# Kernel tuning notes

Hardware: AMD Instinct MI355X
Metric: run time of the kernel (lower is better)

Reference implementation:

```python
"""Hybrid parallel-branch decoder layer (Griffin-style gated merge of three token mixers).

Inputs:
  x         (BATCH, SEQ, D_MODEL)  residual stream
  mem       (BATCH, MEM_LEN, D_MODEL) fixed memory tokens
  positions (BATCH, SEQ) int32 absolute positions used by rotary embeddings
  per-layer parameters stacked along a leading DEPTH axis
Output:
  (BATCH, SEQ, D_MODEL)

Per layer: h = RMSNorm(x); one combined input projection of h is partitioned into
  branch A: DSA sparse attention (lightweight ReLU indexer -> top-k key gather) + SiLU gate path
  branch B: multi-head latent attention (low-rank q / kv, decoupled rotary key) + SiLU gate path
  branch M: 4-head cross-attention into the memory tokens + SiLU gate path
  three per-channel sigmoid merge gates (one per branch)
Each branch output * silu(gate path) is projected to D_MODEL, the branches are merged by
their sigmoid gates, and one output projection returns to the residual stream.
"""
import jax, jax.numpy as jnp
from jax import lax
import numpy as np

D_MODEL = 1024
BATCH = 8
SEQ = 2048
DEPTH = 1

MEM_LEN = 256
ROPE_THETA = 500000.0
EPS = 1e-6
NEG = -1e30
Q_BLOCK = 128
N_BRANCH = 3
BRANCH_WIDTH = 512
A_HEADS = 8
A_HEAD_DIM = 64
A_ROT = A_HEAD_DIM // 4
IDX_HEADS = 8
IDX_DIM = 64
TOPK_MAX = 256
B_HEADS = 8
B_NOPE = 64
B_ROPE = 32
B_VDIM = 64
B_QK = B_NOPE + B_ROPE
B_Q_RANK = 384
B_KV_RANK = 256
M_HEADS = 4
M_HEAD_DIM = 128

SPLITS = (
    A_HEADS * A_HEAD_DIM,
    A_HEADS * A_HEAD_DIM,
    A_HEADS * A_HEAD_DIM,
    IDX_HEADS * IDX_DIM,
    IDX_DIM,
    IDX_HEADS,
    BRANCH_WIDTH,
    B_Q_RANK,
    B_KV_RANK,
    B_ROPE,
    BRANCH_WIDTH,
    M_HEADS * M_HEAD_DIM,
    BRANCH_WIDTH,
    N_BRANCH * D_MODEL,
)
D_IN = (4 * A_HEADS * A_HEAD_DIM + IDX_DIM + IDX_HEADS + BRANCH_WIDTH
        + B_Q_RANK + B_KV_RANK + B_ROPE + BRANCH_WIDTH
        + M_HEADS * M_HEAD_DIM + BRANCH_WIDTH + N_BRANCH * D_MODEL)


def rms_norm(x, g):
    xf = x.astype(jnp.float32)
    y = xf * lax.rsqrt(jnp.mean(xf * xf, axis=-1, keepdims=True) + EPS)
    return (y * g.astype(jnp.float32)).astype(x.dtype)


def rope_tables(positions, rot_dim):
    inv_freq = ROPE_THETA ** (-(jnp.arange(0, rot_dim, 2, dtype=jnp.float32) / rot_dim))
    ang = positions.astype(jnp.float32)[..., None] * inv_freq
    return jnp.cos(ang), jnp.sin(ang)


def rotate(x, cos, sin):
    half = x.shape[-1] // 2
    x1 = x[..., :half].astype(jnp.float32)
    x2 = x[..., half:].astype(jnp.float32)
    return jnp.concatenate([x1 * cos - x2 * sin, x2 * cos + x1 * sin], axis=-1).astype(x.dtype)


def partial_rope(x, cos, sin):
    rd = 2 * cos.shape[-1]
    return jnp.concatenate([rotate(x[..., :rd], cos, sin), x[..., rd:]], axis=-1)


def to_blocks(t, nb):
    b = t.shape[0]
    return jnp.moveaxis(t.reshape((b, nb, Q_BLOCK) + t.shape[2:]), 1, 0)


def from_blocks(t):
    t = jnp.moveaxis(t, 0, 1)
    return t.reshape((t.shape[0], t.shape[1] * t.shape[2]) + t.shape[3:])


def dsa_attention(q, k, v, qi, ki, wi):
    """q,k,v (B,S,H,D); qi (B,S,HI,DI); ki (B,S,DI); wi (B,S,HI). Causal top-k sparse attention."""
    b, s, h, d = q.shape
    nb = s // Q_BLOCK
    topk = min(TOPK_MAX, s // 4)
    key_pos = jnp.arange(s)
    ki_f = ki.astype(jnp.float32)
    scale = d ** -0.5

    def one_block(args):
        qb, qib, wib, start = args
        q_pos = start + jnp.arange(Q_BLOCK)
        causal = key_pos[None, :] <= q_pos[:, None]
        dots = jnp.einsum('bqhc,bsc->bhqs', qib.astype(jnp.float32), ki_f) * (IDX_DIM ** -0.5)
        index = jnp.einsum('bhqs,bqh->bqs', jax.nn.relu(dots),
                           wib.astype(jnp.float32) * (IDX_HEADS ** -0.5))
        index = jnp.where(causal[None], index, NEG)
        _, idx = lax.top_k(index, topk)
        valid = idx <= q_pos[None, :, None]
        k_sel = jax.vmap(lambda kb, ib: kb[ib])(k, idx)
        v_sel = jax.vmap(lambda vb, ib: vb[ib])(v, idx)
        sc = jnp.einsum('bqhd,bqkhd->bhqk', qb, k_sel).astype(jnp.float32) * scale
        sc = jnp.where(valid[:, None], sc, NEG)
        p = jax.nn.softmax(sc, axis=-1).astype(v.dtype)
        return jnp.einsum('bhqk,bqkhd->bqhd', p, v_sel)

    starts = jnp.arange(nb) * Q_BLOCK
    out = lax.map(one_block, (to_blocks(q, nb), to_blocks(qi, nb), to_blocks(wi, nb), starts))
    return from_blocks(out)


def causal_attention(q, k, v):
    """Dense causal attention swept over 128-query blocks. q,k (B,S,H,Dq); v (B,S,H,Dv)."""
    b, s, h, dq = q.shape
    nb = s // Q_BLOCK
    key_pos = jnp.arange(s)
    scale = dq ** -0.5

    def one_block(args):
        qb, start = args
        q_pos = start + jnp.arange(Q_BLOCK)
        sc = jnp.einsum('bqhd,bkhd->bhqk', qb, k).astype(jnp.float32) * scale
        sc = jnp.where((key_pos[None, :] <= q_pos[:, None])[None, None], sc, NEG)
        p = jax.nn.softmax(sc, axis=-1).astype(v.dtype)
        return jnp.einsum('bhqk,bkhd->bqhd', p, v)

    starts = jnp.arange(nb) * Q_BLOCK
    return from_blocks(lax.map(one_block, (to_blocks(q, nb), starts)))


def setup_inputs(seed: int = 0) -> dict:
    key = jax.random.key(seed)
    ks = jax.random.split(key, 24)
    f32 = jnp.float32

    def w(k, shape, fan_in):
        return jax.random.normal(k, shape, f32) * (fan_in ** -0.5)

    def gain(k, shape):
        return 1.0 + 0.02 * jax.random.normal(k, shape, f32)

    x = jax.random.normal(ks[0], (BATCH, SEQ, D_MODEL), f32)
    mem = jax.random.normal(ks[1], (BATCH, MEM_LEN, D_MODEL), f32)
    offsets = jax.random.randint(ks[2], (BATCH, 1), 0, 4096, dtype=jnp.int32)
    positions = offsets + jnp.arange(SEQ, dtype=jnp.int32)[None, :]
    return {
        "x": x,
        "mem": mem,
        "positions": positions,
        "g_norm": gain(ks[3], (DEPTH, D_MODEL)),
        "w_in": w(ks[4], (DEPTH, D_MODEL, D_IN), D_MODEL),
        "g_qn_a": gain(ks[5], (DEPTH, A_HEAD_DIM)),
        "g_kn_a": gain(ks[6], (DEPTH, A_HEAD_DIM)),
        "g_cq": gain(ks[7], (DEPTH, B_Q_RANK)),
        "g_ckv": gain(ks[8], (DEPTH, B_KV_RANK)),
        "w_uq": w(ks[9], (DEPTH, B_Q_RANK, B_HEADS * B_QK), B_Q_RANK),
        "w_ukv": w(ks[10], (DEPTH, B_KV_RANK, B_HEADS * (B_NOPE + B_VDIM)), B_KV_RANK),
        "g_qn_b": gain(ks[11], (DEPTH, B_QK)),
        "g_kn_b": gain(ks[12], (DEPTH, B_QK)),
        "g_mem": gain(ks[13], (DEPTH, D_MODEL)),
        "w_mem_kv": w(ks[14], (DEPTH, D_MODEL, 2 * M_HEADS * M_HEAD_DIM), D_MODEL),
        "g_qn_m": gain(ks[15], (DEPTH, M_HEAD_DIM)),
        "g_kn_m": gain(ks[16], (DEPTH, M_HEAD_DIM)),
        "w_branch": w(ks[17], (DEPTH, N_BRANCH, BRANCH_WIDTH, D_MODEL), BRANCH_WIDTH),
        "w_out": w(ks[18], (DEPTH, D_MODEL, D_MODEL), D_MODEL),
    }


def reference(x, mem, positions, g_norm, w_in, g_qn_a, g_kn_a, g_cq, g_ckv, w_uq, w_ukv,
              g_qn_b, g_kn_b, g_mem, w_mem_kv, g_qn_m, g_kn_m, w_branch, w_out):
    b, s, _ = x.shape
    m_len = mem.shape[1]
    cos_a, sin_a = rope_tables(positions, A_ROT)
    cos_b, sin_b = rope_tables(positions, B_ROPE)
    split_at = [int(o) for o in np.cumsum(SPLITS)[:-1]]

    for layer in range(DEPTH):
        h = rms_norm(x, g_norm[layer])
        proj = h @ w_in[layer]
        (q_a, k_a, v_a, q_i, k_i, w_i, z_a, c_q, c_kv, k_rope, z_b, q_m, z_m,
         gate_logits) = jnp.split(proj, split_at, axis=-1)

        q_a = partial_rope(rms_norm(q_a.reshape(b, s, A_HEADS, A_HEAD_DIM), g_qn_a[layer]),
                           cos_a[:, :, None], sin_a[:, :, None])
        k_a = partial_rope(rms_norm(k_a.reshape(b, s, A_HEADS, A_HEAD_DIM), g_kn_a[layer]),
                           cos_a[:, :, None], sin_a[:, :, None])
        v_a = v_a.reshape(b, s, A_HEADS, A_HEAD_DIM)
        q_i = partial_rope(q_i.reshape(b, s, IDX_HEADS, IDX_DIM), cos_a[:, :, None], sin_a[:, :, None])
        k_i = partial_rope(k_i, cos_a, sin_a)
        o_a = dsa_attention(q_a, k_a, v_a, q_i, k_i, w_i)

        q_b = (rms_norm(c_q, g_cq[layer]) @ w_uq[layer]).reshape(b, s, B_HEADS, B_QK)
        kv_b = (rms_norm(c_kv, g_ckv[layer]) @ w_ukv[layer]).reshape(b, s, B_HEADS, B_NOPE + B_VDIM)
        k_nope, v_b = kv_b[..., :B_NOPE], kv_b[..., B_NOPE:]
        k_b = jnp.concatenate(
            [k_nope, jnp.broadcast_to(k_rope[:, :, None, :], (b, s, B_HEADS, B_ROPE))], axis=-1)
        q_b = rms_norm(q_b, g_qn_b[layer])
        k_b = rms_norm(k_b, g_kn_b[layer])
        q_b = jnp.concatenate(
            [q_b[..., :B_NOPE], rotate(q_b[..., B_NOPE:], cos_b[:, :, None], sin_b[:, :, None])], axis=-1)
        k_b = jnp.concatenate(
            [k_b[..., :B_NOPE], rotate(k_b[..., B_NOPE:], cos_b[:, :, None], sin_b[:, :, None])], axis=-1)
        o_b = causal_attention(q_b, k_b, v_b)

        kv_m = (rms_norm(mem, g_mem[layer]) @ w_mem_kv[layer]).reshape(b, m_len, 2, M_HEADS, M_HEAD_DIM)
        k_m = rms_norm(kv_m[:, :, 0], g_kn_m[layer])
        v_m = kv_m[:, :, 1]
        q_m = rms_norm(q_m.reshape(b, s, M_HEADS, M_HEAD_DIM), g_qn_m[layer])
        sc_m = jnp.einsum('bqhd,bmhd->bhqm', q_m, k_m).astype(jnp.float32) * (M_HEAD_DIM ** -0.5)
        p_m = jax.nn.softmax(sc_m, axis=-1).astype(v_m.dtype)
        o_m = jnp.einsum('bhqm,bmhd->bqhd', p_m, v_m)

        ys = jnp.stack([
            o_a.reshape(b, s, BRANCH_WIDTH) * jax.nn.silu(z_a),
            o_b.reshape(b, s, BRANCH_WIDTH) * jax.nn.silu(z_b),
            o_m.reshape(b, s, BRANCH_WIDTH) * jax.nn.silu(z_m),
        ], axis=0)
        branch = jnp.einsum('nbsw,nwd->nbsd', ys, w_branch[layer])
        gates = jax.nn.sigmoid(
            gate_logits.reshape(b, s, N_BRANCH, D_MODEL).astype(jnp.float32)).astype(x.dtype)
        merged = jnp.einsum('bsnd,nbsd->bsd', gates, branch)
        x = x + merged @ w_out[layer]
    return x
```

## Files before the change

### kernel.hip

```cpp
#include <hip/hip_runtime.h>
#include <cstdio>
#include <cstdint>
namespace pg8 {
#define PG8_LAS __attribute__((address_space(3)))
typedef unsigned short bf16_t;
typedef short bf16x8 __attribute__((ext_vector_type(8)));
typedef float f32x4 __attribute__((ext_vector_type(4)));
typedef unsigned u32x4 __attribute__((ext_vector_type(4)));
constexpr int BM = 256, BK = 64, HALF = 128, HTB = HALF * BK * 2  , STAGE_BYTES = 8 * HTB, NXCD = 8, WGM = 8;

__host__ __device__ __forceinline__ int lds_byte(int r, int c) { const int st = (r >> 4) * 2 + (c >> 5), rr = r & 15, cc = c & 31, ob = rr * 64 + cc * 2; return st * 1024 + (ob ^ (((ob >> 9) & 1) << 5)); }
__host__ __device__ __forceinline__ void stage_rc(int b, int& R, int& C) { const int st = b / 1024, sb = b % 1024, swz = sb ^ (((sb >> 9) & 1) << 5); R = (st >> 1) * 16 + swz / 64; C = (st & 1) * 32 + (swz % 64) / 2; }
__host__ __device__ __forceinline__ int perm32(int rho) { const int n = rho >> 4, i = rho & 15; return 8 * (i >> 2) + 4 * n + (i & 3); }

struct Unit { int pm, pn; };
struct Gemm { const bf16_t* A; const bf16_t* Bt; int M, N, K, lda; };

struct StaticOrder {
    int nM, nN, nwg, G, c;
    __host__ __device__ void init(int M, int N, int G_, int c_) { nM = M / BM; nN = N / BM; nwg = nM * nN; G = G_; c = c_; }
    __host__ __device__ bool next(int i, Unit& u) const {
        const long L = (long)i * G + c; if (L >= nwg) return false;
        int wgid = (int)L; { const int q = nwg / NXCD, r = nwg % NXCD, xcd = wgid % NXCD, off = wgid / NXCD; wgid = (xcd < r ? xcd * (q + 1) : r * (q + 1) + (xcd - r) * q) + off; }
        const int nig = WGM * nN, gid = wgid / nig, fm = gid * WGM, gsz = (nM - fm) < WGM ? (nM - fm) : WGM;
        u.pm = fm + ((wgid % nig) % gsz); u.pn = (wgid % nig) / gsz; return true;
    }
    __device__ __forceinline__ void a_ready(const Unit&) const {}
    __device__ __forceinline__ void done(const Unit&) const {}
};

__device__ __forceinline__ unsigned cvt_pk_bf16(float lo, float hi) { unsigned r; asm volatile("v_cvt_pk_bf16_f32 %0, %1, %2" : "=v"(r) : "v"(lo), "v"(hi)); return r; }
typedef float f32x2 __attribute__((ext_vector_type(2)));
__device__ __forceinline__ f32x2 gelu_pk(f32x2 v) {
    const f32x2 av = __builtin_elementwise_abs(v), d = av * 0.2316418882f + 1.0f;
    f32x2 t; t.x = __builtin_amdgcn_rcpf(d.x); t.y = __builtin_amdgcn_rcpf(d.y);
    f32x2 q = t * 0.5307027145f + (-0.7265760135f); q = q * t + 0.7107068705f; q = q * t + (-0.142248368f); q = q * t + 0.127414796f; q = q * t;
    const f32x2 s = (v * v) * (-0.72134752044f);
    f32x2 e; e.x = __builtin_amdgcn_exp2f(s.x); e.y = __builtin_amdgcn_exp2f(s.y);
    const f32x2 m = v * (q * e), r = v - m;
    f32x2 o; o.x = v.x < 0.f ? m.x : r.x; o.y = v.y < 0.f ? m.y : r.y; return o;
}

template <int ACT  > struct EpiBf16 {
    static constexpr bool PERM = true, AFTER_DRAIN = false; static_assert(ACT == 0 || ACT == 1, "EpiBf16: ACT is 0 (none) or 1 (gelu_pk)");
    bf16_t* O; int ldc; const float* bias; int split_cols; size_t split_stride; float scale0;
    __device__ __forceinline__ void operator()(const f32x4 (&acc)[2][2][4][2], const Unit& u, int wr, int wc, int fr, int fq) const {
        const int row0 = u.pm * BM + wr * 64 + fr; int colt = u.pn * BM; bf16_t* base = O;
        float sc = 1.f; if (split_cols) { const int t = colt / split_cols; base += (size_t)t * split_stride; colt -= t * split_cols; if (t == 0) sc = scale0; }
        const int col0 = colt + wc * 32 + 8 * fq, bcol0 = u.pn * BM + wc * 32 + 8 * fq;
        f32x4 bv[2][2];
#pragma unroll
        for (int bj = 0; bj < 2; ++bj)
#pragma unroll
            for (int n = 0; n < 2; ++n) bv[bj][n] = bias ? *(const f32x4*)(bias + bcol0 + bj * HALF + 4 * n) : (f32x4){0.f, 0.f, 0.f, 0.f};
#pragma unroll
        for (int ai = 0; ai < 2; ++ai)
#pragma unroll
            for (int m = 0; m < 4; ++m) { bf16_t* rowp = base + (size_t)(row0 + ai * HALF + m * 16) * ldc + col0;
#pragma unroll
                for (int bj = 0; bj < 2; ++bj) { f32x4 v0 = acc[ai][bj][m][0] + bv[bj][0], v1 = acc[ai][bj][m][1] + bv[bj][1];
                    if (ACT == 1) { f32x2 a = gelu_pk((f32x2){v0[0], v0[1]}), b = gelu_pk((f32x2){v0[2], v0[3]}), c = gelu_pk((f32x2){v1[0], v1[1]}), d = gelu_pk((f32x2){v1[2], v1[3]});
                        v0 = (f32x4){a.x, a.y, b.x, b.y}; v1 = (f32x4){c.x, c.y, d.x, d.y}; }
                    v0 = v0 * sc; v1 = v1 * sc; u32x4 w; w.x = cvt_pk_bf16(v0[0], v0[1]); w.y = cvt_pk_bf16(v0[2], v0[3]); w.z = cvt_pk_bf16(v1[0], v1[1]); w.w = cvt_pk_bf16(v1[2], v1[3]);
                    *(u32x4*)(rowp + bj * HALF) = w; } }
    }
};
template <class Epi, class Sched, bool ALIGN_EPI = false, bool SP2 = false>
__device__ __forceinline__ void gemm_phase(PG8_LAS unsigned char* lds, const Gemm g, const Sched& S, const Epi& E) {
    int tid_ = threadIdx.x; asm volatile("" : "+v"(tid_));
    const int tid = tid_, wid = __builtin_amdgcn_readfirstlane(tid >> 6), lane = tid & 63, wr = wid >> 2, wc = wid & 3, fr = lane & 15, fq = lane >> 4;
    const int K = g.K, nt = K / BK;
    unsigned voffA[2], voffB[2];
#pragma unroll
    for (int i = 0; i < 2; ++i) { int R, C; stage_rc(tid * 16 + i * 8192, R, C); const int Rb = Epi::PERM ? ((R & ~31) + perm32(R & 31)) : R;
        voffA[i] = (unsigned)(R * g.lda + C) * 2u; voffB[i] = (unsigned)(Rb * K + C) * 2u; }
    const size_t kstep = (size_t)(BK * 2);
    const size_t hstepA = (size_t)HALF * g.lda * 2, hstepB = (size_t)HALF * K * 2;
    const size_t tstepA = 2 * hstepA, tstepB = 2 * hstepB;
    const unsigned ldsw = (unsigned)wid * 1024u;
    const int aoff = lds_byte(wr * 64 + fr, fq * 8), boff = lds_byte(wc * 32 + fr, fq * 8);
#define PG8_SA(b, h) (((b) * 2 + (h)) * HTB)
#define PG8_SB(b, h) ((4 + (b) * 2 + (h)) * HTB)
#define PG8_STAGE(bufoff, gbase, voff) do { _Pragma("unroll") for (int _i = 0; _i < 2; ++_i) \
        __builtin_amdgcn_global_load_lds((const unsigned*)((const char*)(gbase) + (voff)[_i]), (PG8_LAS unsigned*)(lds + (bufoff) + ldsw + _i * 8192), 16, 0, 0); } while (0)
#define PG8_LDA(dst, b, h) do { _Pragma("unroll") for (int m = 0; m < 4; ++m) _Pragma("unroll") for (int k = 0; k < 2; ++k) dst[m][k] = *(const PG8_LAS bf16x8*)(lds + PG8_SA(b, h) + aoff + m * 2048 + k * 1024); } while (0)
#define PG8_LDB(dst, b, h) do { _Pragma("unroll") for (int n = 0; n < 2; ++n) _Pragma("unroll") for (int k = 0; k < 2; ++k) dst[n][k] = *(const PG8_LAS bf16x8*)(lds + PG8_SB(b, h) + boff + n * 2048 + k * 1024); } while (0)
#define PG8_MMA(ai, bj, At, Bt) do { __builtin_amdgcn_s_setprio(1); _Pragma("unroll") for (int m = 0; m < 4; ++m) _Pragma("unroll") for (int n = 0; n < 2; ++n) _Pragma("unroll") for (int k = 0; k < 2; ++k) \
        acc[ai][bj][m][n] = __builtin_amdgcn_mfma_f32_16x16x32_bf16(Bt[n][k], At[m][k], acc[ai][bj][m][n], 0, 0, 0); __builtin_amdgcn_s_setprio(0); } while (0)
#define PG8_WAIT_V(n) asm volatile("s_waitcnt vmcnt(" #n ")" ::: "memory")
#define PG8_WAIT_L(n) asm volatile("s_waitcnt lgkmcnt(" #n ")" ::: "memory")
#define PG8_BAR __builtin_amdgcn_s_barrier()
#define PG8_SCHED __builtin_amdgcn_sched_barrier(0)
    Unit cur, nxt; int ui = 0;
    if (!S.next(0, cur)) return;
    f32x4 acc[2][2][4][2];
#pragma unroll
    for (int a = 0; a < 2; ++a)
#pragma unroll
        for (int b = 0; b < 2; ++b)
#pragma unroll
            for (int m = 0; m < 4; ++m)
#pragma unroll
                for (int n = 0; n < 2; ++n) acc[a][b][m][n] = (f32x4){0.f, 0.f, 0.f, 0.f};
    bf16x8 At[4][2], B0[2][2], B1[2][2];
    const char* cA = (const char*)g.A + (size_t)cur.pm * tstepA; const char* cB = (const char*)g.Bt + (size_t)cur.pn * tstepB;
    S.a_ready(cur);
    if constexpr (SP2) {
        PG8_STAGE(PG8_SB(0, 0), cB, voffB); PG8_STAGE(PG8_SB(0, 1), cB + hstepB, voffB); PG8_STAGE(PG8_SA(0, 0), cA, voffA); PG8_STAGE(PG8_SA(0, 1), cA + hstepA, voffA);
        if (wr == 1) PG8_BAR;
        PG8_WAIT_V(2); PG8_BAR;
        PG8_STAGE(PG8_SB(1, 0), cB + kstep, voffB); PG8_STAGE(PG8_SA(1, 0), cA + kstep, voffA); PG8_STAGE(PG8_SB(1, 1), cB + hstepB + kstep, voffB);
        PG8_WAIT_V(6); PG8_BAR;
    } else {
        PG8_STAGE(PG8_SB(0, 0), cB, voffB); PG8_STAGE(PG8_SA(0, 0), cA, voffA); PG8_STAGE(PG8_SB(0, 1), cB + hstepB, voffB); PG8_STAGE(PG8_SA(0, 1), cA + hstepA, voffA);
        if (wr == 1) PG8_BAR;
        PG8_WAIT_V(4); PG8_BAR;
        PG8_STAGE(PG8_SB(1, 0), cB + kstep, voffB); PG8_STAGE(PG8_SA(1, 0), cA + kstep, voffA); PG8_STAGE(PG8_SB(1, 1), cB + hstepB + kstep, voffB);
        PG8_WAIT_V(6); PG8_BAR;
    }
    for (;;) {
        const bool has_next = S.next(ui + 1, nxt);
        const char* nA = has_next ? (const char*)g.A + (size_t)nxt.pm * tstepA : cA; const char* nB = has_next ? (const char*)g.Bt + (size_t)nxt.pn * tstepB : cB;
        for (int t = 0; t < nt; t += 2) {
            const bool last = (t == nt - 2);
            const char* a1 = cA + (size_t)(t + 1) * kstep;
            const char* a2 = last ? nA : cA + (size_t)(t + 2) * kstep; const char* b2 = last ? nB : cB + (size_t)(t + 2) * kstep;
            const char* a3 = a2 + kstep; const char* b3 = b2 + kstep;
            if (last && has_next) S.a_ready(nxt);
            if constexpr (SP2) {
            PG8_LDB(B0, 0, 0); PG8_LDB(B1, 0, 1); PG8_SCHED; PG8_LDA(At, 0, 0); PG8_STAGE(PG8_SA(1, 1), a1 + hstepA, voffA);
            PG8_WAIT_V(8); PG8_WAIT_L(0); PG8_BAR; PG8_MMA(0, 0, At, B0); PG8_MMA(0, 1, At, B1); PG8_BAR; PG8_SCHED;
            PG8_LDA(At, 0, 1); PG8_STAGE(PG8_SB(0, 0), b2, voffB); PG8_STAGE(PG8_SB(0, 1), b2 + hstepB, voffB); PG8_STAGE(PG8_SA(0, 0), a2, voffA);
            PG8_WAIT_V(8); PG8_WAIT_L(0); PG8_BAR; PG8_MMA(1, 0, At, B0); PG8_MMA(1, 1, At, B1); PG8_BAR; PG8_SCHED;
            PG8_LDB(B0, 1, 0); PG8_LDB(B1, 1, 1); PG8_SCHED; PG8_LDA(At, 1, 0); PG8_STAGE(PG8_SA(0, 1), a2 + hstepA, voffA);
            PG8_WAIT_V(8); PG8_WAIT_L(0); PG8_BAR; PG8_MMA(0, 0, At, B0); PG8_MMA(0, 1, At, B1); PG8_BAR; PG8_SCHED;
            PG8_LDA(At, 1, 1); PG8_STAGE(PG8_SB(1, 0), b3, voffB); PG8_STAGE(PG8_SB(1, 1), b3 + hstepB, voffB); PG8_STAGE(PG8_SA(1, 0), a3, voffA);
            PG8_WAIT_V(8); PG8_WAIT_L(0); PG8_BAR; PG8_MMA(1, 0, At, B0); PG8_MMA(1, 1, At, B1); PG8_BAR; PG8_SCHED;
            } else {
            PG8_LDB(B0, 0, 0); PG8_SCHED; PG8_LDA(At, 0, 0); PG8_STAGE(PG8_SA(1, 1), a1 + hstepA, voffA);
            PG8_WAIT_L(8); PG8_BAR; PG8_WAIT_L(0); PG8_MMA(0, 0, At, B0); PG8_BAR; PG8_SCHED;
            PG8_LDB(B1, 0, 1); PG8_STAGE(PG8_SB(0, 0), b2, voffB);
            PG8_BAR; PG8_WAIT_L(0); PG8_MMA(0, 1, At, B1); PG8_BAR;
            PG8_LDA(At, 0, 1); PG8_STAGE(PG8_SA(0, 0), a2, voffA);
            PG8_BAR; PG8_WAIT_L(0); PG8_MMA(1, 0, At, B0); PG8_BAR; PG8_SCHED;
            PG8_STAGE(PG8_SB(0, 1), b2 + hstepB, voffB);
            PG8_WAIT_V(6); PG8_BAR; PG8_MMA(1, 1, At, B1); PG8_BAR;
            PG8_LDB(B0, 1, 0); PG8_SCHED; PG8_LDA(At, 1, 0); PG8_STAGE(PG8_SA(0, 1), a2 + hstepA, voffA);
            PG8_WAIT_L(8); PG8_BAR; PG8_WAIT_L(0); PG8_MMA(0, 0, At, B0); PG8_BAR; PG8_SCHED;
            PG8_LDB(B1, 1, 1); PG8_STAGE(PG8_SB(1, 0), b3, voffB);
            PG8_BAR; PG8_WAIT_L(0); PG8_MMA(0, 1, At, B1); PG8_BAR;
            PG8_LDA(At, 1, 1); PG8_STAGE(PG8_SA(1, 0), a3, voffA);
            PG8_BAR; PG8_WAIT_L(0); PG8_MMA(1, 0, At, B0); PG8_BAR; PG8_SCHED;
            PG8_STAGE(PG8_SB(1, 1), b3 + hstepB, voffB);
            PG8_WAIT_V(6); PG8_BAR; PG8_MMA(1, 1, At, B1); PG8_BAR;
            }
        }
        if constexpr (ALIGN_EPI) { if (wr == 0) PG8_BAR; }
        if constexpr (!Epi::AFTER_DRAIN) { E(acc, cur, wr, wc, fr, fq); S.done(cur); }
        if (!has_next) break;
#pragma unroll
        for (int a = 0; a < 2; ++a)
#pragma unroll
            for (int b = 0; b < 2; ++b)
#pragma unroll
                for (int m = 0; m < 4; ++m)
#pragma unroll
                    for (int n = 0; n < 2; ++n) acc[a][b][m][n] = (f32x4){0.f, 0.f, 0.f, 0.f};
        cur = nxt; cA = nA; cB = nB; ++ui;
        if constexpr (ALIGN_EPI) { if (wr == 1) PG8_BAR; }
    }
    PG8_WAIT_V(0);
    if constexpr (!ALIGN_EPI) { if (wr == 0) PG8_BAR; }
    PG8_BAR;
    if constexpr (Epi::AFTER_DRAIN) { E.fused(acc, cur, wr, wc, fr, fq, lds, wid, lane); S.done(cur); }
#undef PG8_SA
#undef PG8_SB
#undef PG8_STAGE
#undef PG8_LDA
#undef PG8_LDB
#undef PG8_MMA
#undef PG8_WAIT_V
#undef PG8_WAIT_L
#undef PG8_BAR
#undef PG8_SCHED
}
}

#define LAS __attribute__((address_space(3)))
typedef unsigned short bf16;
typedef unsigned v4u __attribute__((ext_vector_type(4)));
typedef unsigned v2u __attribute__((ext_vector_type(2)));
typedef float f32x4 __attribute__((ext_vector_type(4)));
typedef float f32x16 __attribute__((ext_vector_type(16)));
typedef short bf16x8 __attribute__((ext_vector_type(8)));
typedef short s16x4 __attribute__((ext_vector_type(4)));
typedef float f32x2_t __attribute__((ext_vector_type(2)));
typedef __bf16 bf16x2_t __attribute__((ext_vector_type(2)));

constexpr int NB = 8, SEQ = 2048, DM = 1024, TT = NB * SEQ;
constexpr int DIN = 7912, NP = 7936;
constexpr int PP = 3840, NZG = 4096;
constexpr int MEML = 256;
constexpr float EPS = 1e-6f, NEGF = -1e30f;
constexpr int C_QA = 0, C_KA = 512, C_VA = 1024, C_QI = 1536, C_KI = 2048, C_WI = 2112, C_CQ = 2120, C_CKV = 2504, C_KR = 2760, C_QM = 2792, C_ZM = 3304;
constexpr int C_YA = C_QI, C_YB = C_CQ, C_YM = C_VA;
// ... 608 lines not shown
                const bf16x8 a0 = *(const LAS bf16x8*)(Kc + r * KP + 16 * ks + 8 * hh);
                const bf16x8 a1 = *(const LAS bf16x8*)(Kc + (32 + r) * KP + 16 * ks + 8 * hh);
                s0 = __builtin_amdgcn_mfma_f32_32x32x16_bf16(a0, qf[ks], s0, 0, 0, 0);
                s1 = __builtin_amdgcn_mfma_f32_32x32x16_bf16(a1, qf[ks], s1, 0, 0, 0);
            }
            float mx = s0[0];
#pragma unroll
            for (int i = 1; i < 16; ++i) mx = __builtin_fmaxf(mx, s0[i]);
#pragma unroll
            for (int i = 0; i < 16; ++i) mx = __builtin_fmaxf(mx, s1[i]);
            mx = half_max(mx);
            const float m_new = __builtin_fmaxf(m_run, mx);
            const float alpha = __builtin_amdgcn_exp2f(m_run - m_new);
            m_run = m_new;
            float ls = 0.f;
#pragma unroll
            for (int i = 0; i < 16; ++i) { s0[i] = __builtin_amdgcn_exp2f(s0[i] - m_new); s1[i] = __builtin_amdgcn_exp2f(s1[i] - m_new); ls += s0[i] + s1[i]; }
            l_run = l_run * alpha + ls;
#pragma unroll
            for (int mt = 0; mt < NMT; ++mt)
#pragma unroll
                for (int i = 0; i < 16; ++i) o[mt][i] *= alpha;
            v4u pf[2][2];
#pragma unroll
            for (int s = 0; s < 2; ++s) {
                pf[0][s] = (v4u){pk2(s0[8 * s], s0[8 * s + 1]), pk2(s0[8 * s + 2], s0[8 * s + 3]), pk2(s0[8 * s + 4], s0[8 * s + 5]), pk2(s0[8 * s + 6], s0[8 * s + 7])};
                pf[1][s] = (v4u){pk2(s1[8 * s], s1[8 * s + 1]), pk2(s1[8 * s + 2], s1[8 * s + 3]), pk2(s1[8 * s + 4], s1[8 * s + 5]), pk2(s1[8 * s + 6], s1[8 * s + 7])};
            }
#pragma unroll
            for (int mt = 0; mt < NMT; ++mt)
#pragma unroll
                for (int p = 0; p < 2; ++p)
#pragma unroll
                    for (int s = 0; s < 2; ++s) {
                        const LAS bf16* vp = Vc + (32 * mt + r) * VP + 32 * p + 16 * s + 4 * hh;
                        const s16x4 lo = *(const LAS s16x4*)(vp), hi = *(const LAS s16x4*)(vp + 8);
                        const bf16x8 a = (bf16x8){lo[0], lo[1], lo[2], lo[3], hi[0], hi[1], hi[2], hi[3]};
                        o[mt] = __builtin_amdgcn_mfma_f32_32x32x16_bf16(a, __builtin_bit_cast(bf16x8, pf[p][s]), o[mt], 0, 0, 0);
                    }
        }
        const float inv = 1.0f / half_sum(l_run);
        const size_t row = (size_t)(qlo + r);
#pragma unroll
        for (int mt = 0; mt < NMT; ++mt)
#pragma unroll
            for (int g4 = 0; g4 < 4; ++g4) {
                const int d = 32 * mt + 8 * g4 + 4 * hh;
                const v2u zw = *(const v2u*)(Zb + row * PP + d); const float z[4] = {bflo(zw.x), bfhi(zw.x), bflo(zw.y), bfhi(zw.y)};
                float ov[4];
#pragma unroll
                for (int i = 0; i < 4; ++i) ov[i] = o[mt][4 * g4 + i] * inv * (z[i] * __builtin_amdgcn_rcpf(1.0f + __expf(-z[i])));
                v2u ow; ow.x = pk2(ov[0], ov[1]); ow.y = pk2(ov[2], ov[3]);
                *(v2u*)(Ob + row * PP + d) = ow;
            }
    }
}

__device__ __forceinline__ bf16* gate_row(bf16* G0, bf16* G1, size_t row) { return row < 8192 ? G0 + row * 3072 : G1 + (row - 8192) * 3072; }
struct EpiZG {
    static constexpr bool PERM = true, AFTER_DRAIN = false;
    bf16* P; bf16* G0; bf16* G1;
    __device__ __forceinline__ void operator()(const pg8::f32x4 (&acc)[2][2][4][2], const pg8::Unit& u, int wr, int wc, int fr, int fq) const {
        const int row0 = u.pm * 256 + wr * 64 + fr, cl = wc * 32 + 8 * fq;
        const bool isz = u.pn < 4;
        const int ycol = (u.pn < 2 ? C_YA : C_YB) + (u.pn & 1) * 256, gcol = (u.pn - 4) * 256;
#pragma unroll
        for (int ai = 0; ai < 2; ++ai)
#pragma unroll
            for (int m = 0; m < 4; ++m) { const size_t row = (size_t)(row0 + ai * 128 + m * 16);
#pragma unroll
                for (int bj = 0; bj < 2; ++bj) {
                    const pg8::f32x4 v0 = acc[ai][bj][m][0], v1 = acc[ai][bj][m][1];
                    float rr[8] = {v0[0], v0[1], v0[2], v0[3], v1[0], v1[1], v1[2], v1[3]};
                    if (isz) { bf16* dst = P + row * PP + ycol + cl + bj * 128; const v4u old = *(const v4u*)dst; float yv[8]; UNPACK8(old, yv);
#pragma unroll
                        for (int e = 0; e < 8; ++e) rr[e] = yv[e] * (rr[e] * __builtin_amdgcn_rcpf(1.0f + __expf(-rr[e])));
                        *(v4u*)dst = PACK8(rr); }
                    else { bf16* dst = gate_row(G0, G1, row) + gcol + cl + bj * 128;
#pragma unroll
                        for (int e = 0; e < 8; ++e) rr[e] = __builtin_amdgcn_rcpf(1.0f + __expf(-rr[e]));
                        *(v4u*)dst = PACK8(rr); } } }
    }
};
struct EpiMerge {
    static constexpr bool PERM = true, AFTER_DRAIN = false;
    bf16* Mg; bf16* G0; bf16* G1; int nbr;
    __device__ __forceinline__ void operator()(const pg8::f32x4 (&acc)[2][2][4][2], const pg8::Unit& u, int wr, int wc, int fr, int fq) const {
        const int row0 = u.pm * 256 + wr * 64 + fr, col0 = u.pn * 256 + wc * 32 + 8 * fq;
#pragma unroll
        for (int ai = 0; ai < 2; ++ai)
#pragma unroll
            for (int m = 0; m < 4; ++m) { const size_t row = (size_t)(row0 + ai * 128 + m * 16);
#pragma unroll
                for (int bj = 0; bj < 2; ++bj) { const int col = col0 + bj * 128;
                    const v4u gwd = *(const v4u*)(gate_row(G0, G1, row) + nbr * 1024 + col);
                    float gl[8]; UNPACK8(gwd, gl);
                    const pg8::f32x4 v0 = acc[ai][bj][m][0], v1 = acc[ai][bj][m][1];
                    float rr[8] = {v0[0], v0[1], v0[2], v0[3], v1[0], v1[1], v1[2], v1[3]};
#pragma unroll
                    for (int e = 0; e < 8; ++e) rr[e] *= gl[e];
                    bf16* dst = Mg + row * 1024 + col;
                    if (nbr > 0) { const v4u old = *(const v4u*)dst; float ol[8]; UNPACK8(old, ol);
#pragma unroll
                        for (int e = 0; e < 8; ++e) rr[e] += ol[e]; }
                    *(v4u*)dst = PACK8(rr); } }
    }
};
struct EpiOut {
    static constexpr bool PERM = true, AFTER_DRAIN = false;
    const float* X; float* Out;
    __device__ __forceinline__ void operator()(const pg8::f32x4 (&acc)[2][2][4][2], const pg8::Unit& u, int wr, int wc, int fr, int fq) const {
        const int row0 = u.pm * 256 + wr * 64 + fr, col0 = u.pn * 256 + wc * 32 + 8 * fq;
#pragma unroll
        for (int ai = 0; ai < 2; ++ai)
#pragma unroll
            for (int m = 0; m < 4; ++m) { const size_t row = (size_t)(row0 + ai * 128 + m * 16);
#pragma unroll
                for (int bj = 0; bj < 2; ++bj) { const size_t p = row * 1024 + col0 + bj * 128;
                    const f32x4 x0 = *(const f32x4*)(X + p), x1 = *(const f32x4*)(X + p + 4);
                    const pg8::f32x4 a0 = acc[ai][bj][m][0], a1 = acc[ai][bj][m][1];
                    *(f32x4*)(Out + p) = (f32x4){x0[0] + a0[0], x0[1] + a0[1], x0[2] + a0[2], x0[3] + a0[3]};
                    *(f32x4*)(Out + p + 4) = (f32x4){x1[0] + a1[0], x1[1] + a1[1], x1[2] + a1[2], x1[3] + a1[3]}; } }
    }
};

#define XB_TMO      128
#define XB_XCNT(j)  (256  + 64 * (j))
#define XB_XSUB(j)  (1280 + 64 * (j))
#define XB_XGEN(j)  (2304 + 64 * (j))
#define XB_TOP      3328
#define XB_TOPGEN   3392
#define XCD_BAR_WORDS 3456
#define XB_SPIN_CAP (1u << 18)

__device__ __forceinline__ unsigned xb_ld(unsigned* p)              { return __hip_atomic_load(p, __ATOMIC_RELAXED, __HIP_MEMORY_SCOPE_AGENT); }
__device__ __forceinline__ unsigned xb_add(unsigned* p, unsigned v) { return __hip_atomic_fetch_add(p, v, __ATOMIC_RELAXED, __HIP_MEMORY_SCOPE_AGENT); }
__device__ __forceinline__ unsigned xb_xcc_id() { return (unsigned)__builtin_amdgcn_s_getreg((3 << 11) | 20) & 0xFu; }
#define XB_SPIN(cond, bar) do { unsigned _sp = 0; while (cond) { __builtin_amdgcn_s_sleep(1); \
    if ((++_sp & 255u) == 0u) { if (xb_ld(&(bar)[XB_TMO])) break; if (_sp > XB_SPIN_CAP) { atomicAdd(&(bar)[XB_TMO], 1u); break; } } } } while (0)

struct XcdBarrier {
    unsigned* bar; unsigned x;
    volatile LAS unsigned* st;
};

__device__ __forceinline__ XcdBarrier xcd_barrier_post(unsigned* bar, volatile LAS unsigned* st) {
    XcdBarrier b; b.bar = bar; b.x = xb_xcc_id(); b.st = st;
    if (threadIdx.x == 0) (void)xb_add(&bar[XB_XCNT(b.x)], 1u);
    return b;
}
__device__ __forceinline__ void xcd_barrier_complete(unsigned* bar, unsigned x, unsigned& nloc, unsigned& nx) {
    const unsigned G = gridDim.x * gridDim.y * gridDim.z;
    unsigned sum, cnt, mine, sp = 0u;
    for (;;) {
        sum = 0u; cnt = 0u; mine = 0u;
#pragma unroll
        for (unsigned j = 0; j < 16; ++j) { const unsigned c = xb_ld(&bar[XB_XCNT(j)]); sum += c; cnt += (c > 0u) ? 1u : 0u; mine = (j == x) ? c : mine; }
        if (sum == G) break;
        __builtin_amdgcn_s_sleep(1);
        if ((++sp & 255u) == 0u) { if (xb_ld(&bar[XB_TMO])) break; if (sp > XB_SPIN_CAP) { atomicAdd(&bar[XB_TMO], 1u); break; } }
    }
    nloc = mine > 0u ? mine : 1u; nx = cnt > 0u ? cnt : 1u;
}

__device__ __forceinline__ void xcd_barrier(const XcdBarrier& b) {
    asm volatile("s_waitcnt vmcnt(0)" ::: "memory");
    __syncthreads();
    if (threadIdx.x == 0) {
        unsigned* bar = b.bar;
        __builtin_amdgcn_s_waitcnt(0);
        unsigned nloc = b.st[0], nx = b.st[1];
// ... 5 lines not shown
            asm volatile("s_waitcnt vmcnt(0)" ::: "memory");
            const unsigned og = xb_add(&bar[XB_TOP], 1u);
            const unsigned tg = og / nx;
            if (og + 1u == (tg + 1u) * nx) xb_add(&bar[XB_TOPGEN], 1u);
            else XB_SPIN(xb_ld(&bar[XB_TOPGEN]) == tg, bar);
            __builtin_amdgcn_fence(__ATOMIC_ACQUIRE, "agent");
            xb_add(&bar[XB_XGEN(b.x)], 1u);
            asm volatile("s_waitcnt vmcnt(0)" ::: "memory");
        } else {
            XB_SPIN(xb_ld(&bar[XB_XGEN(b.x)]) == gen, bar);
            __builtin_amdgcn_fence(__ATOMIC_ACQUIRE, "agent");
            asm volatile("s_waitcnt vmcnt(0)" ::: "memory");
        }
    }
    __syncthreads();
}

template <int DQK, int DV, int MODE>
__device__ __forceinline__ void att_call(bool strip, LAS unsigned char* lds, const bf16* Qb, int qpitch, const bf16* Kb, int kpitch, const bf16* VTb, int skv, const unsigned* maskb, const bf16* Zb, bf16* Ob, int q0) {
    if (ATT_STRIP != 0 && strip) attn_unit<DQK, DV, MODE, ATT_STRIP>(lds, Qb, qpitch, Kb, kpitch, VTb, skv, maskb, Zb, Ob, q0);
    else attn_unit<DQK, DV, MODE, 0>(lds, Qb, qpitch, Kb, kpitch, VTb, skv, maskb, Zb, Ob, q0);
}
struct Args { const float* in[19]; const int* pos; float* out; unsigned char* ws; };
typedef const __attribute__((address_space(4))) Args* kargs_t;
#define PHASE_BEGIN \
    kargs_t ap_ = (kargs_t)__builtin_amdgcn_kernarg_segment_ptr(); asm volatile("" : "+s"(ap_)); \
    int tid = threadIdx.x; asm volatile("" : "+v"(tid)); \
    const int lane = tid & 63, wave = __builtin_amdgcn_readfirstlane(tid >> 6), G = gridDim.x, NGW = G * 8, gw = blockIdx.x * 8 + wave; \
    unsigned char* const ws = ap_->ws; unsigned char* const dob = (unsigned char*)ap_->out; const int* const pos = ap_->pos; float* const outp = ap_->out; unsigned* const ctl = (unsigned*)(ws + WS_CTL); \
    const float* const x = ap_->in[0]; const float* const mem = ap_->in[1]; \
    const float* const g_norm = ap_->in[3]; const float* const w_in = ap_->in[4]; const float* const g_qn_a = ap_->in[5]; const float* const g_kn_a = ap_->in[6]; \
    const float* const g_cq = ap_->in[7]; const float* const g_ckv = ap_->in[8]; const float* const w_uq = ap_->in[9]; const float* const w_ukv = ap_->in[10]; \
    const float* const g_qn_b = ap_->in[11]; const float* const g_kn_b = ap_->in[12]; const float* const g_mem = ap_->in[13]; const float* const w_mem_kv = ap_->in[14]; \
    const float* const g_qn_m = ap_->in[15]; const float* const g_kn_m = ap_->in[16]; const float* const w_branch = ap_->in[17]; const float* const w_out = ap_->in[18]; \
    bf16* const WinT = (bf16*)(ws + WS_WIN); bf16* const WuqT = (bf16*)(ws + WS_WUQ); bf16* const WukvT = (bf16*)(ws + WS_WUKV); bf16* const WmemT = (bf16*)(ws + WS_WMEM); \
    bf16* const WbrT = (bf16*)(ws + WS_WBR); bf16* const WoutT = (bf16*)(ws + WS_WOUT); \
    float* const ropeA = (float*)(ws + WS_ROPEA); float* const ropeB = (float*)(ws + WS_ROPEB); \
    bf16* const MN = (bf16*)(ws + WS_MN); bf16* const KVM = (bf16*)(ws + WS_KVM); bf16* const VTM = (bf16*)(ws + WS_VTM); \
    float* const WI = (float*)(ws + WS_WI); unsigned* const MASK = (unsigned*)(ws + WS_MASK); \
    bf16* const VTA = (bf16*)(dob + DO_VTA); bf16* const VTB = (bf16*)(dob + DO_VTB); bf16* const KB = (bf16*)(dob + DO_KB); \
    bf16* const Hh = (bf16*)(ws + WS_H); bf16* const MG = (bf16*)(ws + WS_H); bf16* const QB = (bf16*)(ws + WS_QB); \
    bf16* const KVB = (bf16*)(ws + WS_KVB); bf16* const GT0 = (bf16*)(dob + DO_G0); bf16* const GT1 = (bf16*)(ws + WS_G1); bf16* const P = (bf16*)(ws + WS_P); \
    (void)lane; (void)NGW; (void)gw; (void)ctl; \
    (void)pos; (void)outp; (void)x; (void)mem; (void)g_norm; (void)w_in; (void)g_qn_a; (void)g_kn_a; (void)g_cq; (void)g_ckv; (void)w_uq; (void)w_ukv; (void)g_qn_b; (void)g_kn_b; (void)g_mem; (void)w_mem_kv; \
    (void)g_qn_m; (void)g_kn_m; (void)w_branch; (void)w_out; (void)WinT; (void)WuqT; (void)WukvT; (void)WmemT; (void)WbrT; (void)WoutT; (void)ropeA; (void)ropeB; (void)MN; (void)KVM; (void)VTM; (void)WI; (void)MASK; \
    (void)VTA; (void)VTB; (void)Hh; (void)KB; (void)QB; (void)KVB; (void)MG; (void)GT0; (void)GT1; (void)P
#define GRID_BARRIER() do { kargs_t bp_ = (kargs_t)__builtin_amdgcn_kernarg_segment_ptr(); asm volatile("" : "+s"(bp_)); \
    XcdBarrier b_; b_.bar = (unsigned*)(bp_->ws + WS_CTL) + 4096; b_.x = xb_xcc_id(); b_.st = (volatile LAS unsigned*)(lds + LDS_BYTES - 32); xcd_barrier(b_); } while (0)

__global__ void __launch_bounds__(512, 2) fwd_kernel(Args a) {
    extern __shared__ __attribute__((aligned(16))) unsigned char lds_raw[];
    LAS unsigned char* const lds = (LAS unsigned char*)lds_raw;
    volatile LAS int* const slot = (volatile LAS int*)(lds + LDS_SLOT);
    if (threadIdx.x < 16) ((LAS unsigned*)(lds + LDS_BYTES - 64))[threadIdx.x] = 0u;
    __syncthreads();
    (void)xcd_barrier_post((unsigned*)(a.ws + WS_CTL) + 4096, (volatile LAS unsigned*)(lds + LDS_BYTES - 32));

    for (int rep = 0; rep < REP_P0; ++rep) { PHASE_BEGIN;
        LAS float* scr = (LAS float*)(lds + wave * 16384);
        constexpr int I_IN = 16 * (NP / 32), I_UQ = 6 * 24, I_UKV = 4 * 32, I_MEM = 16 * 32, I_BR = 8 * 32, I_OUT = 16 * 32;
        constexpr int NITEMS = I_IN + I_UQ + I_UKV + I_MEM + 3 * I_BR + I_OUT;
        for (int it = gw; it < NITEMS; it += NGW) {
            int r = it;
            if (r < I_IN) { transpose_item<true>(w_in, 1024, DIN, NP, WinT, scr, r, lane); continue; } r -= I_IN;
            if (r < I_UQ) { transpose_item<false>(w_uq, 384, 768, 768, WuqT, scr, r, lane); continue; } r -= I_UQ;
            if (r < I_UKV) { transpose_item<false>(w_ukv, 256, 1024, 1024, WukvT, scr, r, lane); continue; } r -= I_UKV;
            if (r < I_MEM) { transpose_item<false>(w_mem_kv, 1024, 1024, 1024, WmemT, scr, r, lane); continue; } r -= I_MEM;
            if (r < 3 * I_BR) { const int nb = r / I_BR; transpose_item<false>(w_branch + (size_t)nb * 512 * 1024, 512, 1024, 1024, WbrT + (size_t)nb * 1024 * 512, scr, r % I_BR, lane); continue; } r -= 3 * I_BR;
            transpose_item<false>(w_out, 1024, 1024, 1024, WoutT, scr, r, lane);
        }
        for (int idx = blockIdx.x * 512 + tid; idx < TT * 24; idx += G * 512) {
            const int t = idx / 24, i = idx % 24; const float pf = (float)pos[t];
            if (i < 8) { const float ang = pf * INVA[i]; ropeA[t * 16 + i] = cosf(ang); ropeA[t * 16 + 8 + i] = sinf(ang); }
            else { const int j = i - 8; const float ang = pf * INVB[j]; ropeB[t * 32 + j] = cosf(ang); ropeB[t * 32 + 16 + j] = sinf(ang); }
        }
        for (int m = gw; m < NB * MEML; m += NGW) rms_row_1024(mem + (size_t)m * DM, g_mem, MN + (size_t)m * DM, lane);
        for (int rp = 0; rp < REP_PH; ++rp)
        for (int m = gw; m < TT; m += NGW) rms_row_1024(x + (size_t)m * DM, g_norm, Hh + (size_t)m * DM, lane);
    }
    GRID_BARRIER();
    for (int es = 0; es < EXTRA_SYNCS; ++es) GRID_BARRIER();

    for (int rep = 0; rep < REP_G1; ++rep) { PHASE_BEGIN;
        pg8::Gemm g{Hh, WinT, TT, PP, 1024, 1024}; pg8::StaticOrder S; S.init(TT, PP, G, (int)blockIdx.x);
        pg8::EpiBf16<0> E{P, PP, nullptr, 0, 0, 1.f};
        pg8::gemm_phase<pg8::EpiBf16<0>, pg8::StaticOrder, true, true>(lds, g, S, E);
    }
    { PHASE_BEGIN;
        pg8::Gemm g{MN, WmemT, NB * MEML, 1024, 1024, 1024}; pg8::StaticOrder S; S.init(NB * MEML, 1024, G, (int)((blockIdx.x + 64) % G));
        pg8::EpiBf16<0> E{KVM, 1024, nullptr, 0, 0, 1.f};
        pg8::gemm_phase<pg8::EpiBf16<0>, pg8::StaticOrder, true, true>(lds, g, S, E);
    }
    GRID_BARRIER();
    { PHASE_BEGIN;
        float ga[8], gk[8], gq[8], gc[8], gm[8];
#pragma unroll
        for (int j = 0; j < 8; ++j) { ga[j] = g_qn_a[8 * (lane & 7) + j]; gk[j] = g_kn_a[8 * (lane & 7) + j]; gm[j] = g_qn_m[8 * (lane & 15) + j]; gq[j] = lane < 48 ? g_cq[8 * lane + j] : 0.f; gc[j] = lane < 32 ? g_ckv[8 * lane + j] : 0.f; }
        for (int dp = 0; dp < DUMMY_POST1; ++dp)
            for (int m = gw; m < TT; m += NGW)
                post1_row(P + (size_t)m * PP, QB + (size_t)(m & 1023) * 4096, ropeA + (size_t)m * 16, ga, gk, gq, gc, gm, (float*)KVB + (size_t)m * 8, lane);
        for (int m = gw; m < TT; m += NGW)
            post1_row(P + (size_t)m * PP, P + (size_t)m * PP, ropeA + (size_t)m * 16, ga, gk, gq, gc, gm, WI + (size_t)m * 8, lane);
        for (int rt = 0; rt < REP_TR; ++rt)
        transpose_v(P, PP, C_VA, 64, 8, 64, SEQ, NB, VTA, gw, NGW, lane);
        for (int m = gw; m < NB * MEML; m += NGW) km_row(KVM + (size_t)m * 1024, g_kn_m, lane);
        for (int rt = 0; rt < REP_TR; ++rt)
        transpose_v(KVM, 1024, 512, 128, 4, 128, MEML, NB, VTM, gw, NGW, lane);
    }
    GRID_BARRIER();
    for (int rep = 0; rep < REP_G2; ++rep) { PHASE_BEGIN;
        pg8::Gemm g{P + C_CQ, WuqT, TT, 768, 384, PP}; pg8::StaticOrder S; S.init(TT, 768, G, (int)blockIdx.x);
        pg8::EpiBf16<0> E{QB, 768, nullptr, 0, 0, 1.f};
        pg8::gemm_phase<pg8::EpiBf16<0>, pg8::StaticOrder, true, true>(lds, g, S, E);
    }
    for (int rep = 0; rep < REP_G2; ++rep) { PHASE_BEGIN;
        pg8::Gemm g{P + C_CKV, WukvT, TT, 1024, 256, PP}; pg8::StaticOrder S; S.init(TT, 1024, G, (int)((blockIdx.x + 192) % G));
        pg8::EpiBf16<0> E{KVB, 1024, nullptr, 0, 0, 1.f};
        pg8::gemm_phase<pg8::EpiBf16<0>, pg8::StaticOrder, true, true>(lds, g, S, E);
    }
    for (int rep = 0; rep < REP_IDX; ++rep) { if (rep > 0) GRID_BARRIER();
        PHASE_BEGIN;
        unsigned* const q_idx = ctl + 64 * (0 + 4 * rep);
        int u = next_unit(q_idx, slot);
        bf16x8 qf[8][2]; float wq[8];
        if (u < NB * 128) indexer_load_q(P, WI, u, qf, wq);
        while (u < NB * 128) {
            int tk = 0; if (tid == 0) tk = (int)atomicAdd(q_idx, 1u);
            const int tb = 127 - (u >> 3), bb = u & 7;
            int un;
            indexer_unit((LAS float*)lds, P, WI, MASK, bb, tb, qf, wq, tk, slot, NB * 128, un);
            u = un;
        }
    }
    GRID_BARRIER();
    { PHASE_BEGIN;
        LAS float* scr = (LAS float*)(lds + wave * 8192);
        float gqv[12], gkv[12];
#pragma unroll
        for (int e = 0; e < 12; ++e) { gqv[e] = g_qn_b[12 * (lane & 7) + e]; gkv[e] = g_kn_b[12 * (lane & 7) + e]; }
        for (int dp = 0; dp < DUMMY_POST2; ++dp)
            for (int m = gw; m < TT; m += NGW)
                post2_row(QB + (size_t)m * 768, (bf16*)MASK + (size_t)(m & 1023) * 768, KVB + (size_t)m * 1024, P + (size_t)m * PP, (bf16*)MASK + (size_t)(1024 + (m & 1023)) * 768, ropeB + (size_t)m * 32, gqv, gkv, scr, lane);
        for (int m = gw; m < TT; m += NGW)
            post2_row(QB + (size_t)m * 768, QB + (size_t)m * 768, KVB + (size_t)m * 1024, P + (size_t)m * PP, KB + (size_t)m * 768, ropeB + (size_t)m * 32, gqv, gkv, scr, lane);
        for (int rt = 0; rt < REP_TR; ++rt)
        transpose_v(KVB, 1024, 64, 128, 8, 64, SEQ, NB, VTB, gw, NGW, lane);
    }
    GRID_BARRIER();
    for (int rep = 0; rep < REP_ATT; ++rep) { if (rep > 0) GRID_BARRIER();
        PHASE_BEGIN;
        unsigned* const q_att = ctl + 64 * (1 + 4 * rep);
        for (;;) {
            const int u = next_unit(q_att, slot);
            if (u >= 1152) break;
            if (u < 704 || u >= 832) {
                const int uu = u < 704 ? u : u - 128, cls = uu >> 6, bh = uu & 63, bb = bh >> 3, h = bh & 7;
                const bool isA = (0x52a7u >> cls) & 1u; const int qb = (int)((0x11232435467567ull >> (4 * cls)) & 15ull);
                const size_t r0 = (size_t)bb * SEQ;
                if (!isA) attn_unit_pipe<96, 1>(lds, QB + r0 * 768 + h * 96, 768, KB + r0 * 768 + h * 96, 768, VTB + (size_t)((bb * 8 + h) * 64) * SEQ, SEQ, nullptr,
                                                   P + r0 * PP + C_YB + h * 64, qb * 256);
                else attn_unit_pipe<64, 2>(lds, P + r0 * PP + C_QA + h * 64, PP, P + r0 * PP + C_KA + h * 64, PP, VTA + (size_t)((bb * 8 + h) * 64) * SEQ, SEQ, MASK + r0 * 64,
                                           P + r0 * PP + C_YA + h * 64, qb * 256);
            } else {
                const int v = u - 704, hq = v & 3, bh = v >> 2, bb = bh >> 2, h = bh & 3;
                const size_t r0 = (size_t)bb * SEQ;
                attn_unit_mem(lds, P + r0 * PP + C_QM + h * 128, KVM + (size_t)bb * MEML * 1024 + h * 128, VTM + (size_t)((bb * 4 + h) * 128) * MEML,
                              P + r0 * PP + C_ZM + h * 128, P + r0 * PP + C_YM + h * 128, hq * 512);
            }
        }
    }
    GRID_BARRIER();
    for (int rep = 0; rep < 1; ++rep) { PHASE_BEGIN;
        pg8::Gemm g{Hh, WinT + (size_t)PP * 1024, TT, NZG, 1024, 1024}; pg8::StaticOrder S; S.init(TT, NZG, G, (int)blockIdx.x);
        EpiZG E{P, GT0, GT1};
        pg8::gemm_phase<EpiZG, pg8::StaticOrder, true, true>(lds, g, S, E);
    }
    GRID_BARRIER();
    for (int nbr = 0; nbr < 3 * REP_G4; ++nbr) { const int nb = nbr % 3; PHASE_BEGIN;
        pg8::Gemm g{P + (nb == 0 ? C_YA : (nb == 1 ? C_YB : C_YM)), WbrT + (size_t)nb * 1024 * 512, TT, 1024, 512, PP}; pg8::StaticOrder S; S.init(TT, 1024, G, (int)blockIdx.x);
        EpiMerge E{MG, GT0, GT1, nb};
        pg8::gemm_phase<EpiMerge, pg8::StaticOrder, true, true>(lds, g, S, E);
    }
    GRID_BARRIER();
    for (int rep = 0; rep < REP_G5; ++rep) { PHASE_BEGIN;
        pg8::Gemm g{MG, WoutT, TT, 1024, 1024, 1024}; pg8::StaticOrder S; S.init(TT, 1024, G, (int)blockIdx.x);
        EpiOut E{x, outp};
        pg8::gemm_phase<EpiOut, pg8::StaticOrder, true, true>(lds, g, S, E);
    }
}

extern "C" void kernel_launch(void* const* d_in, const int* in_sizes, int n_in, void* d_out, int out_size, void* d_ws, size_t ws_size, hipStream_t stream) {
    static int grid = 0;
    if (grid == 0) {
        if (n_in != 19 || out_size != TT * DM || ws_size < WS_END) { fprintf(stderr, "kernel_launch: unexpected problem (n_in %d, out %d, ws %zu); nothing launched\n", n_in, out_size, ws_size); grid = -1; return; }
        int dev = 0, cus = 0, per_cu = 0;
        if (hipGetDevice(&dev) != hipSuccess || hipDeviceGetAttribute(&cus, hipDeviceAttributeMultiprocessorCount, dev) != hipSuccess) { grid = -1; return; }
        if (hipFuncSetAttribute((const void*)fwd_kernel, hipFuncAttributeMaxDynamicSharedMemorySize, LDS_BYTES) != hipSuccess) { fprintf(stderr, "kernel_launch: hipFuncSetAttribute failed\n"); grid = -1; return; }
        if (hipOccupancyMaxActiveBlocksPerMultiprocessor(&per_cu, (const void*)fwd_kernel, 512, LDS_BYTES) != hipSuccess || per_cu < 1) { fprintf(stderr, "kernel_launch: occupancy query reports %d blocks per CU\n", per_cu); (void)hipGetLastError(); grid = -1; return; }
        grid = cus;
    }
    if (grid < 0) return;
    (void)hipMemsetAsync((char*)d_ws + WS_CTL, 0, 65536, stream);
    Args a{};
    for (int i = 0; i < 19; ++i) a.in[i] = (const float*)d_in[i];
    a.pos = (const int*)d_in[2]; a.out = (float*)d_out; a.ws = (unsigned char*)d_ws;
    hipLaunchKernelGGL(fwd_kernel, dim3(grid), dim3(512), LDS_BYTES, stream, a);
    const hipError_t e = hipPeekAtLastError();
    if (e != hipSuccess) fprintf(stderr, "kernel_launch: launch failed: %s (grid %d)\n", hipGetErrorString(e), grid);
}
```

Measured before the change: 829.2 us.

## Fuse the three branch projection GEMM phases into one grouped GEMM

The three separate branch-projection GEMM phases (one per branch, each feeding the gated merge) become a single grouped GEMM phase. A new MergeOrder scheduler gives each workgroup the same output tile for all three branches in a row, choosing the A source per branch through new pointers in Gemm. The merge epilogue gets the branch index from the tile column. This removes two phase boundaries and their pipeline drain and refill, and keeps the merged output tile hot across the three accumulations. It adds a per-tile pointer select in the GEMM prologue and relies on one workgroup owning all three updates of a tile for correct accumulation.

```diff
diff --git a/kernel.hip b/kernel.hip
--- a/kernel.hip
+++ b/kernel.hip
@@ -14,7 +14,8 @@
 __host__ __device__ __forceinline__ int perm32(int rho) { const int n = rho >> 4, i = rho & 15; return 8 * (i >> 2) + 4 * n + (i & 3); }
 
 struct Unit { int pm, pn; };
-struct Gemm { const bf16_t* A; const bf16_t* Bt; int M, N, K, lda; };
+struct Gemm { const bf16_t* A; const bf16_t* Bt; int M, N, K, lda; const bf16_t* Ag0; const bf16_t* Ag1; const bf16_t* Ag2; int ngrp; };
+__device__ __forceinline__ const char* a_base(const Gemm& g, const Unit& u) { if (!g.ngrp) return (const char*)g.A; const int j = u.pn / g.ngrp; return (const char*)(j == 0 ? g.Ag0 : (j == 1 ? g.Ag1 : g.Ag2)); }
 
 struct StaticOrder {
     int nM, nN, nwg, G, c;
@@ -103,7 +104,7 @@
 #pragma unroll
                 for (int n = 0; n < 2; ++n) acc[a][b][m][n] = (f32x4){0.f, 0.f, 0.f, 0.f};
     bf16x8 At[4][2], B0[2][2], B1[2][2];
-    const char* cA = (const char*)g.A + (size_t)cur.pm * tstepA; const char* cB = (const char*)g.Bt + (size_t)cur.pn * tstepB;
+    const char* cA = a_base(g, cur) + (size_t)cur.pm * tstepA; const char* cB = (const char*)g.Bt + (size_t)cur.pn * tstepB;
     S.a_ready(cur);
     if constexpr (SP2) {
         PG8_STAGE(PG8_SB(0, 0), cB, voffB); PG8_STAGE(PG8_SB(0, 1), cB + hstepB, voffB); PG8_STAGE(PG8_SA(0, 0), cA, voffA); PG8_STAGE(PG8_SA(0, 1), cA + hstepA, voffA);
@@ -120,7 +121,7 @@
     }
     for (;;) {
         const bool has_next = S.next(ui + 1, nxt);
-        const char* nA = has_next ? (const char*)g.A + (size_t)nxt.pm * tstepA : cA; const char* nB = has_next ? (const char*)g.Bt + (size_t)nxt.pn * tstepB : cB;
+        const char* nA = has_next ? a_base(g, nxt) + (size_t)nxt.pm * tstepA : cA; const char* nB = has_next ? (const char*)g.Bt + (size_t)nxt.pn * tstepB : cB;
         for (int t = 0; t < nt; t += 2) {
             const bool last = (t == nt - 2);
             const char* a1 = cA + (size_t)(t + 1) * kstep;
@@ -895,11 +896,18 @@
                         *(v4u*)dst = PACK8(rr); } } }
     }
 };
+struct MergeOrder {
+    pg8::StaticOrder so;
+    __device__ __forceinline__ bool next(int i, pg8::Unit& u) const { pg8::Unit b; if (!so.next(i / 3, b)) return false; u.pm = b.pm; u.pn = (i % 3) * 4 + b.pn; return true; }
+    __device__ __forceinline__ void a_ready(const pg8::Unit&) const {}
+    __device__ __forceinline__ void done(const pg8::Unit&) const {}
+};
 struct EpiMerge {
     static constexpr bool PERM = true, AFTER_DRAIN = false;
-    bf16* Mg; bf16* G0; bf16* G1; int nbr;
+    bf16* Mg; bf16* G0; bf16* G1;
     __device__ __forceinline__ void operator()(const pg8::f32x4 (&acc)[2][2][4][2], const pg8::Unit& u, int wr, int wc, int fr, int fq) const {
-        const int row0 = u.pm * 256 + wr * 64 + fr, col0 = u.pn * 256 + wc * 32 + 8 * fq;
+        const int nbr = u.pn >> 2;
+        const int row0 = u.pm * 256 + wr * 64 + fr, col0 = (u.pn & 3) * 256 + wc * 32 + 8 * fq;
 #pragma unroll
         for (int ai = 0; ai < 2; ++ai)
 #pragma unroll
@@ -1071,12 +1079,12 @@
     for (int es = 0; es < EXTRA_SYNCS; ++es) GRID_BARRIER();
 
     for (int rep = 0; rep < REP_G1; ++rep) { PHASE_BEGIN;
-        pg8::Gemm g{Hh, WinT, TT, PP, 1024, 1024}; pg8::StaticOrder S; S.init(TT, PP, G, (int)blockIdx.x);
+        pg8::Gemm g{Hh, WinT, TT, PP, 1024, 1024, nullptr, nullptr, nullptr, 0}; pg8::StaticOrder S; S.init(TT, PP, G, (int)blockIdx.x);
         pg8::EpiBf16<0> E{P, PP, nullptr, 0, 0, 1.f};
         pg8::gemm_phase<pg8::EpiBf16<0>, pg8::StaticOrder, true, true>(lds, g, S, E);
     }
     { PHASE_BEGIN;
-        pg8::Gemm g{MN, WmemT, NB * MEML, 1024, 1024, 1024}; pg8::StaticOrder S; S.init(NB * MEML, 1024, G, (int)((blockIdx.x + 64) % G));
+        pg8::Gemm g{MN, WmemT, NB * MEML, 1024, 1024, 1024, nullptr, nullptr, nullptr, 0}; pg8::StaticOrder S; S.init(NB * MEML, 1024, G, (int)((blockIdx.x + 64) % G));
         pg8::EpiBf16<0> E{KVM, 1024, nullptr, 0, 0, 1.f};
         pg8::gemm_phase<pg8::EpiBf16<0>, pg8::StaticOrder, true, true>(lds, g, S, E);
     }
@@ -1098,12 +1106,12 @@
     }
     GRID_BARRIER();
     for (int rep = 0; rep < REP_G2; ++rep) { PHASE_BEGIN;
-        pg8::Gemm g{P + C_CQ, WuqT, TT, 768, 384, PP}; pg8::StaticOrder S; S.init(TT, 768, G, (int)blockIdx.x);
+        pg8::Gemm g{P + C_CQ, WuqT, TT, 768, 384, PP, nullptr, nullptr, nullptr, 0}; pg8::StaticOrder S; S.init(TT, 768, G, (int)blockIdx.x);
         pg8::EpiBf16<0> E{QB, 768, nullptr, 0, 0, 1.f};
         pg8::gemm_phase<pg8::EpiBf16<0>, pg8::StaticOrder, true, true>(lds, g, S, E);
     }
     for (int rep = 0; rep < REP_G2; ++rep) { PHASE_BEGIN;
-        pg8::Gemm g{P + C_CKV, WukvT, TT, 1024, 256, PP}; pg8::StaticOrder S; S.init(TT, 1024, G, (int)((blockIdx.x + 192) % G));
+        pg8::Gemm g{P + C_CKV, WukvT, TT, 1024, 256, PP, nullptr, nullptr, nullptr, 0}; pg8::StaticOrder S; S.init(TT, 1024, G, (int)((blockIdx.x + 192) % G));
         pg8::EpiBf16<0> E{KVB, 1024, nullptr, 0, 0, 1.f};
         pg8::gemm_phase<pg8::EpiBf16<0>, pg8::StaticOrder, true, true>(lds, g, S, E);
     }
@@ -1160,19 +1168,20 @@
     }
     GRID_BARRIER();
     for (int rep = 0; rep < 1; ++rep) { PHASE_BEGIN;
-        pg8::Gemm g{Hh, WinT + (size_t)PP * 1024, TT, NZG, 1024, 1024}; pg8::StaticOrder S; S.init(TT, NZG, G, (int)blockIdx.x);
+        pg8::Gemm g{Hh, WinT + (size_t)PP * 1024, TT, NZG, 1024, 1024, nullptr, nullptr, nullptr, 0}; pg8::StaticOrder S; S.init(TT, NZG, G, (int)blockIdx.x);
         EpiZG E{P, GT0, GT1};
         pg8::gemm_phase<EpiZG, pg8::StaticOrder, true, true>(lds, g, S, E);
     }
     GRID_BARRIER();
-    for (int nbr = 0; nbr < 3 * REP_G4; ++nbr) { const int nb = nbr % 3; PHASE_BEGIN;
-        pg8::Gemm g{P + (nb == 0 ? C_YA : (nb == 1 ? C_YB : C_YM)), WbrT + (size_t)nb * 1024 * 512, TT, 1024, 512, PP}; pg8::StaticOrder S; S.init(TT, 1024, G, (int)blockIdx.x);
-        EpiMerge E{MG, GT0, GT1, nb};
-        pg8::gemm_phase<EpiMerge, pg8::StaticOrder, true, true>(lds, g, S, E);
+    for (int rep = 0; rep < REP_G4; ++rep) { PHASE_BEGIN;
+        pg8::Gemm g{P + C_YA, WbrT, TT, 3072, 512, PP, P + C_YA, P + C_YB, P + C_YM, 4};
+        MergeOrder S; S.so.init(TT, 1024, G, (int)blockIdx.x);
+        EpiMerge E{MG, GT0, GT1};
+        pg8::gemm_phase<EpiMerge, MergeOrder, true, true>(lds, g, S, E);
     }
     GRID_BARRIER();
     for (int rep = 0; rep < REP_G5; ++rep) { PHASE_BEGIN;
-        pg8::Gemm g{MG, WoutT, TT, 1024, 1024, 1024}; pg8::StaticOrder S; S.init(TT, 1024, G, (int)blockIdx.x);
+        pg8::Gemm g{MG, WoutT, TT, 1024, 1024, 1024, nullptr, nullptr, nullptr, 0}; pg8::StaticOrder S; S.init(TT, 1024, G, (int)blockIdx.x);
         EpiOut E{x, outp};
         pg8::gemm_phase<EpiOut, pg8::StaticOrder, true, true>(lds, g, S, E);
     }
```

After: 828.5 us. About the same (-0.1%).
